# Performance work log

Hardware: AMD Instinct MI355X
Metric: run time of the kernel (lower is better)

## Reference

```python
"""Two layers of an interleaved hybrid diffusion / flow-matching backbone over latent tokens.

Layer i uses token mixer (i mod 2): 0 = bidirectional multi-scale retention (RetNet,
chunkwise-recurrent form), 1 = short gated convolution (LFM2 style). Every layer is followed
by a dense SwiGLU FFN. Each sub-layer is pre-RMSNorm with adaLN shift/scale/gate from SiLU(c)
for latent tokens, or from SiLU(c_ctx) for context tokens. The context is an un-noised prefix
that shares all layer weights. Context tokens read only context; latent tokens read context and latent.

Inputs:  x (BATCH, SEQ, D_MODEL), c (BATCH, D_MODEL), ctx (BATCH, CTX_LEN, D_MODEL),
         c_ctx (D_MODEL,), plus per-layer parameters.
Output:  latent stream (BATCH, SEQ, D_MODEL).
"""
import jax, jax.numpy as jnp
from jax import lax

D_MODEL = 1024
BATCH = 2
SEQ = 8192
DEPTH = 2

GRID_W = 64
CTX_LEN = 256
N_MIXERS = 2
RET_HEADS = 4
RET_QK_DIM = D_MODEL // RET_HEADS
RET_V_DIM = 2 * D_MODEL // RET_HEADS
RET_CHUNK = 128
DECAY_EXP_FWD = 5.0
DECAY_EXP_BWD = 5.5
ROPE_BASE = 10000.0
CONV_WIDTH = 3
FFN_HIDDEN = -(-8 * D_MODEL // (3 * 256)) * 256
N_RET_LAYERS = (DEPTH + N_MIXERS - 1) // N_MIXERS
N_CONV_LAYERS = DEPTH // N_MIXERS
EPS = 1e-6


def rms_norm(x, gain=None):
    xf = x.astype(jnp.float32)
    y = xf * lax.rsqrt(jnp.mean(xf * xf, axis=-1, keepdims=True) + EPS)
    if gain is not None:
        y = y * gain.astype(jnp.float32)
    return y.astype(x.dtype)


def ada_params(cond, w, b):
    return jnp.split(jax.nn.silu(cond) @ w + b, 6, axis=-1)


def modulate(x, shift, scale):
    return x * (1 + scale) + shift


def rope_1d(x, pos):
    n = x.shape[-1] // 2
    freqs = ROPE_BASE ** (-jnp.arange(n, dtype=jnp.float32) / n)
    ang = pos.astype(jnp.float32)[:, None] * freqs[None, :]
    cos, sin = jnp.cos(ang).astype(x.dtype), jnp.sin(ang).astype(x.dtype)
    x1, x2 = x[..., :n], x[..., n:]
    return jnp.concatenate([x1 * cos - x2 * sin, x1 * sin + x2 * cos], axis=-1)


def rope_2d(x, row, col):
    half = x.shape[-1] // 2
    return jnp.concatenate([rope_1d(x[..., :half], row), rope_1d(x[..., half:], col)], axis=-1)


def retention_log_decays():
    h = jnp.arange(RET_HEADS, dtype=jnp.float32)
    lg_f = jnp.log1p(-jnp.exp2(-DECAY_EXP_FWD - h))
    lg_b = jnp.log1p(-jnp.exp2(-DECAY_EXP_BWD - h))
    return lg_f, lg_b


def retention_chunk_scan(q, k, v, log_g, s0):
    """Forward-direction retention, chunkwise-recurrent form.
    q, k (B,H,L,dk), v (B,H,L,dv), log_g (H,), s0 (B,H,dk,dv) -> out (B,H,L,dv)."""
    bsz, nh, L, _ = q.shape
    dv = v.shape[-1]
    n_chunks = L // RET_CHUNK

    def to_chunks(t):
        return t.reshape(bsz, nh, n_chunks, RET_CHUNK, t.shape[-1]).transpose(2, 0, 1, 3, 4)

    idx = jnp.arange(RET_CHUNK, dtype=jnp.float32)
    diff = idx[:, None] - idx[None, :]
    decay_mat = jnp.where(diff[None] >= 0,
                          jnp.exp(jnp.maximum(diff, 0.0)[None] * log_g[:, None, None]), 0.0)
    q_dec = jnp.exp((idx[None, :] + 1.0) * log_g[:, None])[None, :, :, None]
    k_dec = jnp.exp((RET_CHUNK - 1.0 - idx[None, :]) * log_g[:, None])[None, :, :, None]
    chunk_dec = jnp.exp(RET_CHUNK * log_g)[None, :, None, None]

    def step(s, inp):
        qc, kc, vc = inp
        scores = jnp.einsum('bhid,bhjd->bhij', qc, kc) * decay_mat[None]
        intra = jnp.einsum('bhij,bhje->bhie', scores, vc)
        cross = jnp.einsum('bhid,bhde->bhie', qc * q_dec, s)
        s_new = s * chunk_dec + jnp.einsum('bhjd,bhje->bhde', kc * k_dec, vc)
        return s_new, intra + cross

    _, out = lax.scan(step, s0, (to_chunks(q), to_chunks(k), to_chunks(v)))
    return out.transpose(1, 2, 0, 3, 4).reshape(bsz, nh, L, dv)


def context_state(k, v, log_g, reverse):
    L = k.shape[2]
    j = jnp.arange(L, dtype=jnp.float32)
    dist = j if reverse else (L - 1.0) - j
    w = jnp.exp(dist[None, :] * log_g[:, None])
    return jnp.einsum('bhld,bhle->bhde', k * w[None, :, :, None], v)


def context_parallel(q, k, v, lg_f, lg_b):
    L = q.shape[2]
    idx = jnp.arange(L, dtype=jnp.float32)
    diff = idx[:, None] - idx[None, :]
    d_f = jnp.where(diff[None] >= 0, jnp.exp(jnp.maximum(diff, 0.0)[None] * lg_f[:, None, None]), 0.0)
    d_b = jnp.where(diff[None] <= 0, jnp.exp(jnp.maximum(-diff, 0.0)[None] * lg_b[:, None, None]), 0.0)
    scores = jnp.einsum('bhid,bhjd->bhij', q, k) * (d_f + d_b)[None]
    return jnp.einsum('bhij,bhje->bhie', scores, v)


def retention_output(o, g, w_o):
    bsz, nh, L, dv = o.shape
    o = o * lax.rsqrt(jnp.mean(o * o, axis=-1, keepdims=True) + EPS)
    o = o.transpose(0, 2, 1, 3).reshape(bsz, L, nh * dv).astype(g.dtype)
    return (jax.nn.silu(g) * o) @ w_o


def retention_mixer(ax, ac, w_qkvg, w_o, row, col, with_ctx_out):
    D = D_MODEL
    scale = RET_QK_DIM ** -0.5

    def heads(t, d):
        return t.reshape(t.shape[0], t.shape[1], RET_HEADS, d).transpose(0, 2, 1, 3).astype(jnp.float32)

    qx, kx, vx, gx = jnp.split(ax @ w_qkvg, [D, 2 * D, 4 * D], axis=-1)
    qx = rope_2d(heads(qx, RET_QK_DIM), row, col)
    kx = rope_2d(heads(kx, RET_QK_DIM), row, col) * scale
    vx = heads(vx, RET_V_DIM)

    if with_ctx_out:
        qc, kc, vc, gc = jnp.split(ac @ w_qkvg, [D, 2 * D, 4 * D], axis=-1)
    else:
        kc, vc = jnp.split(ac @ w_qkvg[:, D:4 * D], [D], axis=-1)
    kc = heads(kc, RET_QK_DIM) * scale
    vc = heads(vc, RET_V_DIM)

    lg_f, lg_b = retention_log_decays()
    s_f = context_state(kc, vc, lg_f, reverse=False)
    s_b = context_state(kc, vc, lg_b, reverse=True)

    o_f = retention_chunk_scan(qx, kx, vx, lg_f, s_f)
    o_b = jnp.flip(retention_chunk_scan(jnp.flip(qx, 2), jnp.flip(kx, 2), jnp.flip(vx, 2), lg_b, s_b), 2)
    yx = retention_output(o_f + o_b, gx, w_o)

    yc = None
    if with_ctx_out:
        yc = retention_output(context_parallel(heads(qc, RET_QK_DIM), kc, vc, lg_f, lg_b), gc, w_o)
    return yx, yc


def short_conv(u, w):
    return lax.conv_general_dilated(
        u, w[:, None, :].astype(u.dtype), window_strides=(1,),
        padding=[(CONV_WIDTH // 2, CONV_WIDTH // 2)],
        dimension_numbers=('NWC', 'WIO', 'NWC'), feature_group_count=u.shape[-1])


def conv_mixer(h, w_in, w_conv, w_out):
    b_gate, c_gate, xv = jnp.split(h @ w_in, 3, axis=-1)
    return (b_gate * short_conv(c_gate * xv, w_conv)) @ w_out


def swiglu(h, w1, w3, w2):
    return (jax.nn.silu(h @ w1) * (h @ w3)) @ w2


def setup_inputs(seed: int = 0) -> dict:
    key = jax.random.key(seed)
    ks = jax.random.split(key, 20)
    D, F = D_MODEL, FFN_HIDDEN
    nrm = jax.random.normal
    f32 = jnp.float32
    return {
        "x": nrm(ks[0], (BATCH, SEQ, D), f32),
        "c": nrm(ks[1], (BATCH, D), f32),
        "ctx": nrm(ks[2], (BATCH, CTX_LEN, D), f32),
        "c_ctx": nrm(ks[3], (D,), f32),
        "ada_w": nrm(ks[4], (DEPTH, D, 6 * D), f32) * (0.5 * D ** -0.5),
        "ada_b": nrm(ks[5], (DEPTH, 6 * D), f32) * 0.02,
        "norm_mix": 1.0 + 0.02 * nrm(ks[6], (DEPTH, D), f32),
        "norm_ffn": 1.0 + 0.02 * nrm(ks[7], (DEPTH, D), f32),
        "ret_w_qkvg": nrm(ks[8], (N_RET_LAYERS, D, 6 * D), f32) * D ** -0.5,
        "ret_w_o": nrm(ks[9], (N_RET_LAYERS, 2 * D, D), f32) * (2 * D) ** -0.5,
        "conv_w_in": nrm(ks[10], (N_CONV_LAYERS, D, 3 * D), f32) * D ** -0.5,
        "conv_w": nrm(ks[11], (N_CONV_LAYERS, CONV_WIDTH, D), f32) * CONV_WIDTH ** -0.5,
        "conv_w_out": nrm(ks[12], (N_CONV_LAYERS, D, D), f32) * D ** -0.5,
        "ffn_w1": nrm(ks[13], (DEPTH, D, F), f32) * D ** -0.5,
        "ffn_w3": nrm(ks[14], (DEPTH, D, F), f32) * D ** -0.5,
        "ffn_w2": nrm(ks[15], (DEPTH, F, D), f32) * F ** -0.5,
        "final_norm": 1.0 + 0.02 * nrm(ks[16], (D,), f32),
    }


def reference(x, c, ctx, c_ctx, ada_w, ada_b, norm_mix, norm_ffn, ret_w_qkvg, ret_w_o,
              conv_w_in, conv_w, conv_w_out, ffn_w1, ffn_w3, ffn_w2, final_norm):
    T = x.shape[1]
    rows = T // GRID_W
    row = jnp.repeat(jnp.arange(rows, dtype=jnp.int32), GRID_W)
    col = jnp.tile(jnp.arange(GRID_W, dtype=jnp.int32), rows)

    hx, hc = x, ctx
    for i in range(DEPTH):
        mixer = i % N_MIXERS
        ctx_needed = any(j % N_MIXERS == 0 for j in range(i + 1, DEPTH))
        sh1, sc1, g1, sh2, sc2, g2 = [t[:, None, :] for t in ada_params(c, ada_w[i], ada_b[i])]
        ax = modulate(rms_norm(hx, norm_mix[i]), sh1, sc1)
        if mixer == 0 or ctx_needed:
            csh1, csc1, cg1, csh2, csc2, cg2 = ada_params(c_ctx, ada_w[i], ada_b[i])
            ac = modulate(rms_norm(hc, norm_mix[i]), csh1, csc1)

        if mixer == 0:
            r = i // N_MIXERS
            yx, yc = retention_mixer(ax, ac, ret_w_qkvg[r], ret_w_o[r], row, col, ctx_needed)
        else:
            r = i // N_MIXERS
            yx = conv_mixer(ax, conv_w_in[r], conv_w[r], conv_w_out[r])
            yc = conv_mixer(ac, conv_w_in[r], conv_w[r], conv_w_out[r]) if ctx_needed else None

        hx = hx + g1 * yx
        fx = modulate(rms_norm(hx, norm_ffn[i]), sh2, sc2)
        hx = hx + g2 * swiglu(fx, ffn_w1[i], ffn_w3[i], ffn_w2[i])

        if ctx_needed:
            hc = hc + cg1 * yc
            fc = modulate(rms_norm(hc, norm_ffn[i]), csh2, csc2)
            hc = hc + cg2 * swiglu(fc, ffn_w1[i], ffn_w3[i], ffn_w2[i])

    return rms_norm(hx, final_norm)
```

## Files before the change

### kernel.hip

```cpp
#include <hip/hip_runtime.h>
#include <cstdio>
#include <cstdint>

#define LAS __attribute__((address_space(3)))
#define GAS __attribute__((address_space(1)))
typedef unsigned short bf16;
typedef short bf16x8 __attribute__((ext_vector_type(8)));
typedef float f32x4 __attribute__((ext_vector_type(4)));
typedef float f32x2 __attribute__((ext_vector_type(2)));
typedef unsigned u32x4 __attribute__((ext_vector_type(4)));
typedef unsigned u32x2 __attribute__((ext_vector_type(2)));

__device__ __forceinline__ int opaque(int v) { asm volatile("" : "+v"(v)); return v; }
constexpr int D = 1024, BATCH = 2, SEQ = 8192, M = BATCH * SEQ, CTXL = 256, MC = BATCH * CTXL, NH = 4, DK = 256, DV = 512, FF = 2816, NQ = 6 * D;
constexpr int SC = 512, NSC = SEQ / SC;
constexpr float EPS = 1e-6f;
constexpr int NWAVES = 8, NTHR = 512;

constexpr size_t MiB = 1u << 20, HMiB = 1u << 19;
constexpr size_t WS_CTL = 0, CTL_ZERO_BYTES = 1 * MiB;
constexpr size_t CTL_ADA = 65536;
constexpr size_t WS_MISC = 1 * MiB;
constexpr size_t MS_ROPE = WS_MISC;
constexpr size_t MS_RSTDX = MS_ROPE + 65536;
// ... 23 lines not shown
constexpr size_t WS_CU = 93 * MiB, WS_CB = 125 * MiB, WS_ACV = 157 * MiB;
constexpr size_t WS_W13_0 = 181 * MiB;
constexpr size_t WS_WCI = 203 * MiB;
constexpr size_t WS_W13_1 = 215 * MiB;
constexpr size_t WS_END = 256 * MiB;

namespace pg8 {
typedef unsigned short bf16_t;
constexpr int BM = 256, BK = 64, HALF = 128, HTB = HALF * BK * 2, STAGE_BYTES = 8 * HTB, NXCD = 8, WGM = 8;
__host__ __device__ __forceinline__ int lds_byte(int r, int c) { const int st = (r >> 4) * 2 + (c >> 5), rr = r & 15, cc = c & 31, ob = rr * 64 + cc * 2; return st * 1024 + (ob ^ (((ob >> 9) & 1) << 5)); }
__host__ __device__ __forceinline__ void stage_rc(int b, int& R, int& C) { const int st = b / 1024, sb = b % 1024, swz = sb ^ (((sb >> 9) & 1) << 5); R = (st >> 1) * 16 + swz / 64; C = (st & 1) * 32 + (swz % 64) / 2; }
__host__ __device__ __forceinline__ int perm32(int rho) { const int n = rho >> 4, i = rho & 15; return 8 * (i >> 2) + 4 * n + (i & 3); }
struct Unit { int pm, pn; };
struct Gemm { const bf16_t* A; const bf16_t* Bt; int M, N, K; size_t bstride; };
struct StaticOrder {
    int nM, nN, nwg, G, c;
    __host__ __device__ void init(int M_, int N_, int G_, int c_) { nM = M_ / BM; nN = N_ / BM; nwg = nM * nN; G = G_; c = c_; }
    __host__ __device__ bool next(int i, Unit& u) const {
        const long L = (long)i * G + c; if (L >= nwg) return false;
        int wgid = (int)L; { const int q = nwg / NXCD, r = nwg % NXCD, xcd = wgid % NXCD, off = wgid / NXCD; wgid = (xcd < r ? xcd * (q + 1) : r * (q + 1) + (xcd - r) * q) + off; }
        const int nig = WGM * nN, gid = wgid / nig, fm = gid * WGM, gsz = (nM - fm) < WGM ? (nM - fm) : WGM;
        u.pm = fm + ((wgid % nig) % gsz); u.pn = (wgid % nig) / gsz; return true;
    }
    __device__ __forceinline__ void a_ready(const Unit&) const {}
    __device__ __forceinline__ void done(const Unit&) const {}
};
struct OneUnit { int pm, pn; bool have;
    __device__ __forceinline__ bool next(int i, Unit& u) const { if (i != 0 || !have) return false; u.pm = pm; u.pn = pn; return true; }
    __device__ __forceinline__ void a_ready(const Unit&) const {}
    __device__ __forceinline__ void done(const Unit&) const {}
};
template <class Epi, class Sched, bool ALIGN_EPI, bool SP2, bool SWAP>
__device__ __forceinline__ void gemm_phase(LAS unsigned char* lds, const Gemm g, const Sched& S, const Epi& E, const int tid) {
    const int wid = __builtin_amdgcn_readfirstlane(tid >> 6), lane = tid & 63, wr = wid >> 2, wc = wid & 3, fr = lane & 15, fq = lane >> 4;
    const int K = g.K, nt = K / BK;
    unsigned voffA[2], voffB[2];
#pragma unroll
    for (int i = 0; i < 2; ++i) { int R, C; stage_rc(tid * 16 + i * 8192, R, C); const int Rp = (R & ~31) + perm32(R & 31);
        voffA[i] = (unsigned)((SWAP ? Rp : R) * K + C) * 2u; voffB[i] = (unsigned)((SWAP ? R : Rp) * K + C) * 2u; }
    const size_t kstep = (size_t)(BK * 2);
    const size_t hstep = (size_t)HALF * K * 2;
    const size_t tstep = 2 * hstep;
    const unsigned ldsw = (unsigned)wid * 1024u;
    const int aoff = lds_byte(wr * 64 + fr, fq * 8), boff = lds_byte(wc * 32 + fr, fq * 8);
#define PG8_SA(b, h) (((b) * 2 + (h)) * HTB)
#define PG8_SB(b, h) ((4 + (b) * 2 + (h)) * HTB)
#define PG8_STAGE(bufoff, gbase, voff) do { _Pragma("unroll") for (int _i = 0; _i < 2; ++_i) \
        __builtin_amdgcn_global_load_lds((const unsigned*)((const char*)(gbase) + (voff)[_i]), (LAS unsigned*)(lds + (bufoff) + ldsw + _i * 8192), 16, 0, 0); } while (0)
#define PG8_LDA(dst, b, h) do { _Pragma("unroll") for (int m = 0; m < 4; ++m) _Pragma("unroll") for (int k = 0; k < 2; ++k) dst[m][k] = *(const LAS bf16x8*)(lds + PG8_SA(b, h) + aoff + m * 2048 + k * 1024); } while (0)
#define PG8_LDB(dst, b, h) do { _Pragma("unroll") for (int n = 0; n < 2; ++n) _Pragma("unroll") for (int k = 0; k < 2; ++k) dst[n][k] = *(const LAS bf16x8*)(lds + PG8_SB(b, h) + boff + n * 2048 + k * 1024); } while (0)
#define PG8_MMA(ai, bj, At, Bt) do { __builtin_amdgcn_s_setprio(1); _Pragma("unroll") for (int m = 0; m < 4; ++m) _Pragma("unroll") for (int n = 0; n < 2; ++n) _Pragma("unroll") for (int k = 0; k < 2; ++k) \
        acc[ai][bj][m][n] = SWAP ? __builtin_amdgcn_mfma_f32_16x16x32_bf16(At[m][k], Bt[n][k], acc[ai][bj][m][n], 0, 0, 0) \
                                 : __builtin_amdgcn_mfma_f32_16x16x32_bf16(Bt[n][k], At[m][k], acc[ai][bj][m][n], 0, 0, 0); __builtin_amdgcn_s_setprio(0); } while (0)
#define PG8_WAIT_V(n) asm volatile("s_waitcnt vmcnt(" #n ")" ::: "memory")
#define PG8_WAIT_L(n) asm volatile("s_waitcnt lgkmcnt(" #n ")" ::: "memory")
#define PG8_BAR __builtin_amdgcn_s_barrier()
#define PG8_SCHED __builtin_amdgcn_sched_barrier(0)
    Unit cur, nxt; int ui = 0;
    if (!S.next(0, cur)) return;
    f32x4 acc[2][2][4][2];
#pragma unroll
    for (int a = 0; a < 2; ++a)
#pragma unroll
        for (int b = 0; b < 2; ++b)
#pragma unroll
            for (int m = 0; m < 4; ++m)
#pragma unroll
                for (int n = 0; n < 2; ++n) acc[a][b][m][n] = (f32x4){0.f, 0.f, 0.f, 0.f};
    bf16x8 At[4][2], B0[2][2], B1[2][2];
    const char* cA = (const char*)g.A + (size_t)cur.pm * tstep; const char* cB = (const char*)g.Bt + (size_t)cur.pn * tstep + (cur.pm >= 32 ? g.bstride : 0);
    S.a_ready(cur);
    if constexpr (SP2) {
        PG8_STAGE(PG8_SB(0, 0), cB, voffB); PG8_STAGE(PG8_SB(0, 1), cB + hstep, voffB); PG8_STAGE(PG8_SA(0, 0), cA, voffA); PG8_STAGE(PG8_SA(0, 1), cA + hstep, voffA);
        if (wr == 1) PG8_BAR;
        PG8_WAIT_V(2); PG8_BAR;
        PG8_STAGE(PG8_SB(1, 0), cB + kstep, voffB); PG8_STAGE(PG8_SA(1, 0), cA + kstep, voffA); PG8_STAGE(PG8_SB(1, 1), cB + hstep + kstep, voffB);
        PG8_WAIT_V(6); PG8_BAR;
// ... 13 lines not shown
            const char* a2 = last ? nA : cA + (size_t)(t + 2) * kstep; const char* b2 = last ? nB : cB + (size_t)(t + 2) * kstep;
            const char* a3 = a2 + kstep; const char* b3 = b2 + kstep;
            if (last && has_next) S.a_ready(nxt);
            if constexpr (SP2) {
            PG8_LDB(B0, 0, 0); PG8_LDB(B1, 0, 1); PG8_SCHED; PG8_LDA(At, 0, 0); PG8_STAGE(PG8_SA(1, 1), a1 + hstep, voffA);
            PG8_WAIT_V(8); PG8_WAIT_L(0); PG8_BAR; PG8_MMA(0, 0, At, B0); PG8_MMA(0, 1, At, B1); PG8_BAR; PG8_SCHED;
            PG8_LDA(At, 0, 1); PG8_STAGE(PG8_SB(0, 0), b2, voffB); PG8_STAGE(PG8_SB(0, 1), b2 + hstep, voffB); PG8_STAGE(PG8_SA(0, 0), a2, voffA);
            PG8_WAIT_V(8); PG8_WAIT_L(0); PG8_BAR; PG8_MMA(1, 0, At, B0); PG8_MMA(1, 1, At, B1); PG8_BAR; PG8_SCHED;
            PG8_LDB(B0, 1, 0); PG8_LDB(B1, 1, 1); PG8_SCHED; PG8_LDA(At, 1, 0); PG8_STAGE(PG8_SA(0, 1), a2 + hstep, voffA);
            PG8_WAIT_V(8); PG8_WAIT_L(0); PG8_BAR; PG8_MMA(0, 0, At, B0); PG8_MMA(0, 1, At, B1); PG8_BAR; PG8_SCHED;
            PG8_LDA(At, 1, 1); PG8_STAGE(PG8_SB(1, 0), b3, voffB); PG8_STAGE(PG8_SB(1, 1), b3 + hstep, voffB); PG8_STAGE(PG8_SA(1, 0), a3, voffA);
            PG8_WAIT_V(8); PG8_WAIT_L(0); PG8_BAR; PG8_MMA(1, 0, At, B0); PG8_MMA(1, 1, At, B1); PG8_BAR; PG8_SCHED;
            } else {
            PG8_LDB(B0, 0, 0); PG8_SCHED; PG8_LDA(At, 0, 0); PG8_STAGE(PG8_SA(1, 1), a1 + hstep, voffA);
            PG8_WAIT_L(8); PG8_BAR; PG8_WAIT_L(0); PG8_MMA(0, 0, At, B0); PG8_BAR; PG8_SCHED;
            PG8_LDB(B1, 0, 1); PG8_STAGE(PG8_SB(0, 0), b2, voffB);
            PG8_BAR; PG8_WAIT_L(0); PG8_MMA(0, 1, At, B1); PG8_BAR;
            PG8_LDA(At, 0, 1); PG8_STAGE(PG8_SA(0, 0), a2, voffA);
            PG8_BAR; PG8_WAIT_L(0); PG8_MMA(1, 0, At, B0); PG8_BAR; PG8_SCHED;
            PG8_STAGE(PG8_SB(0, 1), b2 + hstep, voffB);
            PG8_WAIT_V(6); PG8_BAR; PG8_MMA(1, 1, At, B1); PG8_BAR;
            PG8_LDB(B0, 1, 0); PG8_SCHED; PG8_LDA(At, 1, 0); PG8_STAGE(PG8_SA(0, 1), a2 + hstep, voffA);
            PG8_WAIT_L(8); PG8_BAR; PG8_WAIT_L(0); PG8_MMA(0, 0, At, B0); PG8_BAR; PG8_SCHED;
            PG8_LDB(B1, 1, 1); PG8_STAGE(PG8_SB(1, 0), b3, voffB);
            PG8_BAR; PG8_WAIT_L(0); PG8_MMA(0, 1, At, B1); PG8_BAR;
            PG8_LDA(At, 1, 1); PG8_STAGE(PG8_SA(1, 0), a3, voffA);
            PG8_BAR; PG8_WAIT_L(0); PG8_MMA(1, 0, At, B0); PG8_BAR; PG8_SCHED;
            PG8_STAGE(PG8_SB(1, 1), b3 + hstep, voffB);
            PG8_WAIT_V(6); PG8_BAR; PG8_MMA(1, 1, At, B1); PG8_BAR;
            }
        }
        if constexpr (ALIGN_EPI) { if (wr == 0) PG8_BAR; }
        E(acc, cur, wr, wc, fr, fq, ui); S.done(cur);
        if (!has_next) break;
#pragma unroll
        for (int a = 0; a < 2; ++a)
#pragma unroll
            for (int b = 0; b < 2; ++b)
#pragma unroll
                for (int m = 0; m < 4; ++m)
#pragma unroll
                    for (int n = 0; n < 2; ++n) acc[a][b][m][n] = (f32x4){0.f, 0.f, 0.f, 0.f};
        cur = nxt; cA = nA; cB = nB; ++ui;
        if constexpr (ALIGN_EPI) { if (wr == 1) PG8_BAR; }
    }
    PG8_WAIT_V(0);
    if constexpr (!ALIGN_EPI) { if (wr == 0) PG8_BAR; }
    PG8_BAR;
#undef PG8_SA
#undef PG8_SB
#undef PG8_STAGE
#undef PG8_LDA
#undef PG8_LDB
#undef PG8_MMA
#undef PG8_WAIT_V
#undef PG8_WAIT_L
#undef PG8_BAR
#undef PG8_SCHED
}
}

#define RLX_AGENT __ATOMIC_RELAXED, __HIP_MEMORY_SCOPE_AGENT
#define LDS_WAIT() asm volatile("s_waitcnt lgkmcnt(0)" ::: "memory")
typedef __bf16 hbf16x2 __attribute__((ext_vector_type(2)));
__device__ __forceinline__ unsigned pk2(float lo, float hi) { const f32x2 v = {lo, hi}; return __builtin_bit_cast(unsigned, __builtin_convertvector(v, hbf16x2)); }
__device__ __forceinline__ unsigned f2bf(float f) { return pk2(f, 0.f) & 0xffffu; }
__device__ __forceinline__ float bf2f(unsigned h) { return __builtin_bit_cast(float, h << 16); }
__device__ __forceinline__ float bflo(unsigned w) { return __builtin_bit_cast(float, w << 16); }
__device__ __forceinline__ float bfhi(unsigned w) { return __builtin_bit_cast(float, w & 0xffff0000u); }
__device__ __forceinline__ float siluf(float x) { return x * __builtin_amdgcn_rcpf(1.0f + __builtin_amdgcn_exp2f(-1.44269504089f * x)); }
__device__ __forceinline__ float wave_sum(float v) {
#pragma unroll
    for (int o = 1; o < 64; o <<= 1) v += __shfl_xor(v, o);
    return v;
}
__device__ __forceinline__ u32x4 pack8(const f32x4 a, const f32x4 b) { u32x4 w; w.x = pk2(a[0], a[1]); w.y = pk2(a[2], a[3]); w.z = pk2(b[0], b[1]); w.w = pk2(b[2], b[3]); return w; }

using pg8::Unit;
typedef f32x4 Acc[2][2][4][2];
struct EpiQKG {
    bf16* Q; bf16* K; bf16* G; const float* rstd; const float* bias;
// ... 281 lines not shown
    asm volatile("s_waitcnt vmcnt(0)" ::: "memory");
    __syncthreads();
    if (threadIdx.x == 0) {
        unsigned* bar = b.bar;
        __builtin_amdgcn_s_waitcnt(0);
        unsigned nloc = b.st[0], nx = b.st[1];
        if (nloc == 0u) { xcd_barrier_complete(bar, b.x, nloc, nx); b.st[0] = nloc; b.st[1] = nx; }
        const unsigned old = xb_add(&bar[XB_XSUB(b.x)], 1u);
        const unsigned gen = old / nloc;
        if (old + 1u == (gen + 1u) * nloc) {
            __builtin_amdgcn_fence(__ATOMIC_RELEASE, "agent");
            asm volatile("s_waitcnt vmcnt(0)" ::: "memory");
            const unsigned og = xb_add(&bar[XB_TOP], 1u);
            const unsigned tg = og / nx;
            if (og + 1u == (tg + 1u) * nx) xb_add(&bar[XB_TOPGEN], 1u);
            else XB_SPIN(xb_ld(&bar[XB_TOPGEN]) == tg, bar);
            __builtin_amdgcn_fence(__ATOMIC_ACQUIRE, "agent");
            xb_add(&bar[XB_XGEN(b.x)], 1u);
            asm volatile("s_waitcnt vmcnt(0)" ::: "memory");
        } else {
            XB_SPIN(xb_ld(&bar[XB_XGEN(b.x)]) == gen, bar);
            __builtin_amdgcn_fence(__ATOMIC_ACQUIRE, "agent");
            asm volatile("s_waitcnt vmcnt(0)" ::: "memory");
        }
    }
    __syncthreads();
}

enum { IN_X = 0, IN_C, IN_CTX, IN_CCTX, IN_ADAW, IN_ADAB, IN_NMIX, IN_NFFN, IN_WQKVG, IN_WO, IN_WCI, IN_CW, IN_WCO, IN_W1, IN_W3, IN_W2, IN_FN, N_IN };
struct Args { const float* in[N_IN]; float* out; unsigned char* ws; int ph_lo, ph_hi; };
constexpr int CW_BAR = 4096;
constexpr int LDS_BYTES = 163840, MISC_OFF = 163712;
constexpr int NPH = 13;
#ifndef G1SEL
#define G1SEL 7
#endif
#ifndef PHMASK
#define PHMASK 0xFFFF
#endif

__device__ __forceinline__ void transpose_item(const float* W, int Nsrc, int K, bf16* WT, int k0, int n_src0, int dst_row0, LAS float* scr, int lane) {
#pragma unroll
    for (int i = 0; i < 32; ++i) { const int kk = 2 * i + (lane >> 5); scr[kk * 33 + (lane & 31)] = W[(size_t)(k0 + kk) * Nsrc + n_src0 + (lane & 31)]; }
    LDS_WAIT(); asm volatile("" ::: "memory");
    const int c = lane & 7;
#pragma unroll
    for (int j = 0; j < 4; ++j) { const int n = (lane >> 3) + 8 * j; const LAS float* s = scr + (8 * c) * 33 + n;
        u32x4 o; o.x = pk2(s[0 * 33], s[1 * 33]); o.y = pk2(s[2 * 33], s[3 * 33]); o.z = pk2(s[4 * 33], s[5 * 33]); o.w = pk2(s[6 * 33], s[7 * 33]);
        *(u32x4*)(WT + (size_t)(dst_row0 + n) * K + k0 + 8 * c) = o; }
    LDS_WAIT(); asm volatile("" ::: "memory");
}
__device__ __forceinline__ void transpose_item_scaled(const float* W, int Nsrc, bf16* WT0, bf16* WT1, int k0, int n_src0, int dst_row0, LAS float* scr, const LAS float* tab, float& a0, float& a1, int lane) {
    LAS float* s0 = scr; LAS float* s1 = scr + 64 * 33;
#pragma unroll
    for (int i = 0; i < 32; ++i) { const int kk = 2 * i + (lane >> 5); const float w = W[(size_t)(k0 + kk) * Nsrc + n_src0 + (lane & 31)];
        s0[kk * 33 + (lane & 31)] = w * tab[k0 + kk]; s1[kk * 33 + (lane & 31)] = w * tab[1024 + k0 + kk]; a0 += w * tab[2048 + k0 + kk]; a1 += w * tab[3072 + k0 + kk]; }
    LDS_WAIT(); asm volatile("" ::: "memory");
    const int c = lane & 7;
#pragma unroll
    for (int j = 0; j < 4; ++j) { const int n = (lane >> 3) + 8 * j; const LAS float* p0 = s0 + (8 * c) * 33 + n; const LAS float* p1 = s1 + (8 * c) * 33 + n;
        u32x4 o; o.x = pk2(p0[0 * 33], p0[1 * 33]); o.y = pk2(p0[2 * 33], p0[3 * 33]); o.z = pk2(p0[4 * 33], p0[5 * 33]); o.w = pk2(p0[6 * 33], p0[7 * 33]);
        *(u32x4*)(WT0 + (size_t)(dst_row0 + n) * D + k0 + 8 * c) = o;
        o.x = pk2(p1[0 * 33], p1[1 * 33]); o.y = pk2(p1[2 * 33], p1[3 * 33]); o.z = pk2(p1[4 * 33], p1[5 * 33]); o.w = pk2(p1[6 * 33], p1[7 * 33]);
        *(u32x4*)(WT1 + (size_t)(dst_row0 + n) * D + k0 + 8 * c) = o; }
    LDS_WAIT(); asm volatile("" ::: "memory");
}
// ... 110 lines not shown
    extern __shared__ __attribute__((aligned(16))) unsigned char lds_raw[];
    LAS unsigned char* lds = (LAS unsigned char*)lds_raw;
    volatile LAS unsigned* MISC = (volatile LAS unsigned*)(lds + MISC_OFF);
    const int tid0 = threadIdx.x, wave = __builtin_amdgcn_readfirstlane(tid0 >> 6);
    const int G = gridDim.x, bx = blockIdx.x;
    const int vcu = (G % 8 == 0) ? (bx % 8) * (G / 8) + bx / 8 : bx;
    const int gw = vcu * NWAVES + wave, NGW = G * NWAVES;
    unsigned char* ws = args.ws;
    unsigned* ctl = (unsigned*)(ws + WS_CTL);
    float* ADA = (float*)(ws + CTL_ADA);
    float* ROPE = (float*)(ws + MS_ROPE); float* RSTDX = (float*)(ws + MS_RSTDX); float* RSTDC = (float*)(ws + MS_RSTDC);
    float* BIAS1 = (float*)(ws + MS_BIAS1); float* BIAS3 = (float*)(ws + MS_BIAS3); float* BIAS5 = (float*)(ws + MS_BIAS5);
    float* SSQ = (float*)(ws + WS_SSQ);
    bf16* WQKVG = (bf16*)(ws + WS_WQKVG); bf16* WO = (bf16*)(ws + WS_WO); bf16* WCI = (bf16*)(ws + WS_WCI); bf16* WCO = (bf16*)(ws + WS_WCO);
    bf16* W13[2] = {(bf16*)(ws + WS_W13_0), (bf16*)(ws + WS_W13_1)};
    bf16* XB = (bf16*)(ws + WS_XB); bf16* QB = (bf16*)(ws + WS_Q); bf16* KB = (bf16*)(ws + WS_K); bf16* VT = (bf16*)(ws + WS_VT);
    bf16* SFB = (bf16*)(ws + WS_SF); bf16* SBB = (bf16*)(ws + WS_SB); bf16* KC = (bf16*)(ws + WS_KC); bf16* VCT = (bf16*)(ws + WS_VCT); bf16* ACB = (bf16*)(ws + WS_ACB);
    bf16* HID = (bf16*)(ws + WS_HID); bf16* CU = (bf16*)(ws + WS_CU); bf16* CB = (bf16*)(ws + WS_CB); bf16* ACV = (bf16*)(ws + WS_ACV);
    bf16* GB = (bf16*)args.out;
    const float* x = args.in[IN_X];

    for (int u = tid0; u < (LDS_BYTES - 131072) / 4; u += NTHR) ((LAS unsigned*)(lds + 131072))[u] = 0u;
    __syncthreads();
    const bool multi = (args.ph_hi - args.ph_lo) > 1;
    XcdBarrier bar; bar.bar = ctl + CW_BAR; bar.x = 0; bar.st = nullptr;
    if (multi) bar = xcd_barrier_post(ctl + CW_BAR, MISC + 8);

#ifndef PROBE_DUP
#define PROBE_DUP -1
#endif
#ifndef SSVAR
#define SSVAR 0
#endif
    for (int ph0 = args.ph_lo, rep = 0; ph0 < args.ph_hi; ) {
        const int ph = ph0; if (ph == PROBE_DUP && rep == 0) { rep = 1; } else { rep = 0; ++ph0; }
        const int tid = opaque((int)threadIdx.x), lane = tid & 63;
        switch (ph) {
        case 0: if (PHMASK & (1<<0)) {
            { LAS float* sl = (LAS float*)(lds + 131072); LAS f32x4* red = (LAS f32x4*)lds;
              for (int i = tid; i < 3 * D; i += NTHR) { const int r = i >> 10, k = i & (D - 1); sl[i] = siluf(r < 2 ? args.in[IN_C][r * D + k] : args.in[IN_CCTX][k]); }
              __syncthreads();
              for (int it = bx; it < 256; it += G) {
                  const int l = it >> 7, c0 = (it & 127) * 48, cg = tid % 12, kg = tid / 12;
                  if (tid < 504) {
                      const float* W = args.in[IN_ADAW] + (size_t)l * D * NQ + c0 + 4 * cg;
                      f32x4 a0 = {0.f, 0.f, 0.f, 0.f}, a1 = a0, a2 = a0;
#pragma unroll 5
                      for (int k = kg; k < D; k += 42) { const f32x4 w = *(const f32x4*)(W + (size_t)k * NQ); a0 += w * sl[k]; a1 += w * sl[D + k]; a2 += w * sl[2 * D + k]; }
                      red[(kg * 12 + cg) * 3 + 0] = a0; red[(kg * 12 + cg) * 3 + 1] = a1; red[(kg * 12 + cg) * 3 + 2] = a2;
                  }
                  __syncthreads();
                  if (tid < 36) { const int cg2 = tid / 3, r = tid % 3; f32x4 t = *(const f32x4*)(args.in[IN_ADAB] + l * NQ + c0 + 4 * cg2);
                      for (int q = 0; q < 42; ++q) t += red[(q * 12 + cg2) * 3 + r];
                      *(f32x4*)(ADA + (l * 3 + r) * NQ + c0 + 4 * cg2) = t; }
                  __syncthreads();
              }
            }
            { constexpr int I_QKVG = 16 * 96, I_WO = 32 * 16, I_W2 = 44 * 16, I_WCO = 16 * 16;
              constexpr int NIT = I_QKVG + I_WO + 2 * I_W2 + I_WCO;
              f32x4 d0, d1;
              for (int it = gw; it < NIT; it += NGW) {
                  int r = it;
                  if (r < I_QKVG) { const int kb = r / 96, nb = r % 96; tr64<false>(args.in[IN_WQKVG], NQ, D, WQKVG, nullptr, kb * 64, map_qkvg(nb * 64), nb * 64, nullptr, d0, d1, lane); continue; } r -= I_QKVG;
                  if (r < I_WO) { const int kb = r / 16, nb = r % 16; tr64<false>(args.in[IN_WO], D, 2048, WO, nullptr, kb * 64, nb * 64, nb * 64, nullptr, d0, d1, lane); continue; } r -= I_WO;
                  if (r < 2 * I_W2) { const int l = r / I_W2; r %= I_W2; const int kb = r / 16, nb = r % 16;
                      tr64<false>(args.in[IN_W2] + (size_t)l * FF * D, D, FF, (bf16*)(ws + (l ? WS_W2_1 : WS_W2_0)), nullptr, kb * 64, nb * 64, nb * 64, nullptr, d0, d1, lane); continue; } r -= 2 * I_W2;
                  { const int kb = r / 16, nb = r % 16; tr64<false>(args.in[IN_WCO], D, D, WCO, nullptr, kb * 64, nb * 64, nb * 64, nullptr, d0, d1, lane); }
              }
            }
        } break;
        case 1: if (PHMASK & (1<<1)) {
            const float* gain = args.in[IN_NMIX];
            for (int it = 4 * gw; it < 6144; it += 4 * NGW) biasrows<4>(WQKVG + (size_t)it * D, ADA, 0, 2, BIAS1 + it, lane);
            const bool hasctx = vcu < 192;
            const bool isv = vcu >= 64; const int tl = isv ? vcu - 64 : vcu, rb = tl & 7, cbk = tl >> 3, row0 = 64 * rb, col0 = 128 * cbk;
            const int wt0 = (isv ? 4096 : 1024) + col0;
            if (hasctx) {
                modrows<8>(args.in[IN_CTX] + (size_t)(row0 + 8 * wave) * D, gain, ADA + 2 * NQ + D, ACB + (size_t)(row0 + 8 * wave) * D, RSTDC + row0 + 8 * wave, lane);
                biasrows<8>(WQKVG + (size_t)(wt0 + 16 * wave) * D, ADA, 2, 3, BIAS1 + wt0 + 16 * wave, lane);
                biasrows<8>(WQKVG + (size_t)(wt0 + 16 * wave + 8) * D, ADA, 2, 3, BIAS1 + wt0 + 16 * wave + 8, lane);
                asm volatile("s_waitcnt vmcnt(0)" ::: "memory");
                __syncthreads();
            }
            if (hasctx && wave < 4) {
                const int wr2 = wave >> 1, wc2 = wave & 1, fr = lane & 15, fq = lane >> 4;
                const bf16* ap = ACB + (size_t)(row0 + 32 * wr2 + fr) * D + 8 * fq; const bf16* bp = WQKVG + (size_t)(wt0 + 64 * wc2 + fr) * D + 8 * fq;
                f32x4 acc[2][4];
#pragma unroll
                for (int m = 0; m < 2; ++m)
#pragma unroll
                    for (int n = 0; n < 4; ++n) acc[m][n] = (f32x4){0.f, 0.f, 0.f, 0.f};
                for (int k4 = 0; k4 < 32; k4 += 4) {
                    bf16x8 af[4][2], bfg[4][4];
#pragma unroll
                    for (int ks = 0; ks < 4; ++ks) {
#pragma unroll
                        for (int m = 0; m < 2; ++m) af[ks][m] = *(const bf16x8*)(ap + (size_t)(16 * m) * D + 32 * (k4 + ks));
#pragma unroll
                        for (int n = 0; n < 4; ++n) bfg[ks][n] = *(const bf16x8*)(bp + (size_t)(16 * n) * D + 32 * (k4 + ks)); }
#pragma unroll
                    for (int ks = 0; ks < 4; ++ks)
#pragma unroll
                        for (int m = 0; m < 2; ++m)
#pragma unroll
                            for (int n = 0; n < 4; ++n) acc[m][n] = isv ? __builtin_amdgcn_mfma_f32_16x16x32_bf16(af[ks][m], bfg[ks][n], acc[m][n], 0, 0, 0) : __builtin_amdgcn_mfma_f32_16x16x32_bf16(bfg[ks][n], af[ks][m], acc[m][n], 0, 0, 0);
                }
                const int b = rb >> 2;
                if (!isv) {
#pragma unroll
                    for (int m = 0; m < 2; ++m) { const int r = row0 + 32 * wr2 + 16 * m + fr; const float rs = RSTDC[r];
#pragma unroll
                        for (int n = 0; n < 4; ++n) { const int c = col0 + 64 * wc2 + 16 * n + 4 * fq; const f32x4 o = (acc[m][n] * rs + *(const f32x4*)(BIAS1 + 2 * NQ + 1024 + c)) * 0.0625f;
                            u32x2 w; w.x = pk2(o[0], o[1]); w.y = pk2(o[2], o[3]); *(u32x2*)(KC + (size_t)r * D + c) = w; } }
                } else {
#pragma unroll
                    for (int m = 0; m < 2; ++m) { const int t0 = row0 + 32 * wr2 + 16 * m + 4 * fq; const f32x4 rs = *(const f32x4*)(RSTDC + t0);
#pragma unroll
                        for (int n = 0; n < 4; ++n) { const int c = col0 + 64 * wc2 + 16 * n + fr, h = c >> 9, e = c & 511; const f32x4 o = acc[m][n] * rs + BIAS1[2 * NQ + 4096 + c];
                            u32x2 w; w.x = pk2(o[0], o[1]); w.y = pk2(o[2], o[3]); *(u32x2*)(VCT + (size_t)((b * NH + h) * DV + e) * CTXL + (t0 & (CTXL - 1))) = w; } }
                }
            } else {
                const int wk = hasctx ? vcu * 4 + (wave - 4) : 768 + (vcu - 192) * 8 + wave, NWK = 192 * 4 + (G - 192) * 8;
                if (!(SSVAR == 11 && PROBE_DUP == 1 && rep == 1)) for (int r = 4 * wk; r < M; r += 4 * NWK) modrows<4>(x + (size_t)r * D, gain, ADA + (r >> 13) * NQ + D, XB + (size_t)r * D, RSTDX + r, lane);
            }
        } break;
        case 2: if (PHMASK & (1<<2)) {
            if (G1SEL & 1) { pg8::Gemm g{XB, WQKVG, M, 4096, D, 0}; pg8::StaticOrder S; S.init(M, 4096, G, bx);
              EpiQKG E{QB, KB, GB, RSTDX, BIAS1};
              pg8::gemm_phase<EpiQKG, pg8::StaticOrder, true, true, false>(lds, g, S, E, tid); }
            { pg8::Gemm g{XB, WQKVG + (size_t)4096 * D, M, 2048, D, 0}; pg8::StaticOrder S; S.init(M, 2048, G, bx);
              EpiVT E{VT, RSTDX, BIAS1 + 4096, SEQ, 32, -1};
              pg8::gemm_phase<EpiVT, pg8::StaticOrder, true, true, true>(lds, g, S, E, tid); }
        } break;
        case 3: if (PHMASK & (1<<3)) {
            constexpr int KP = 136, BUFB = (64 + 128) * KP * 2;
            for (int u = bx; u < 256; u += G) {
                const int dir = u & 1, bh = (u >> 1) & 7, dkt = (u >> 4) & 3, dvt = u >> 6, b = bh >> 2, h = bh & 3, dk0 = 64 * dkt, dv0 = 128 * dvt;
                const float lg = __builtin_amdgcn_logf(1.0f - __builtin_amdgcn_exp2f(-(dir ? 5.5f : 5.0f) - (float)h)), g128 = __builtin_amdgcn_exp2f(128.0f * lg);
                __syncthreads();
                if (wave >= 4) {
                    const int pt = tid - 256;
                    float wK[4];
#pragma unroll
                    for (int p = 0; p < 4; ++p) { const int t = 32 * p + (pt >> 3); wK[p] = __builtin_amdgcn_exp2f((float)(dir ? t : 127 - t) * lg); }
                    u32x4 kr0[4], vr0[8], kr1[4], vr1[8], kr2[4], vr2[8];
#define SSP_LOAD(step, kr, vr) do { const int s_ = (step); const bool ic_ = s_ < 2; const int c_ = ic_ ? (dir ? 1 - s_ : s_) : (dir ? 65 - s_ : s_ - 2); const int t_ = opaque(pt); \
                        const bf16* ks_ = (ic_ ? KC + (size_t)(b * CTXL + c_ * 128) * D : KB + (size_t)(b * SEQ + c_ * 128) * D) + h * DK + dk0; \
                        const int ld_ = ic_ ? CTXL : 128; const bf16* vs_ = ic_ ? VCT + (size_t)(bh * DV + dv0) * CTXL + c_ * 128 : VT + ((size_t)((bh * 64 + c_) * DV + dv0)) * 128; \
                        _Pragma("unroll") for (int p = 0; p < 4; ++p) kr[p] = *(const u32x4*)(ks_ + (unsigned)((32 * p + (t_ >> 3)) * D + 8 * (t_ & 7))); \
                        _Pragma("unroll") for (int q = 0; q < 8; ++q) vr[q] = *(const u32x4*)(vs_ + (unsigned)(((t_ >> 4) + 16 * q) * ld_ + 8 * (t_ & 15))); } while (0)
#define SSP_WRITE(bufi, kr, vr) do { LAS bf16* kt_ = (LAS bf16*)(lds + (bufi) * BUFB); LAS bf16* vt_ = kt_ + 64 * KP; const int t_ = opaque(pt); \
                        _Pragma("unroll") for (int p = 0; p < 4; ++p) { float f_[8]; unpack8(kr[p], f_); const int c8_ = t_ & 7, tt_ = 32 * p + (t_ >> 3), pos_ = (((tt_ >> 3) ^ c8_) << 3) | (tt_ & 7); \
                            _Pragma("unroll") for (int e = 0; e < 8; ++e) kt_[(8 * c8_ + e) * KP + pos_] = (bf16)f2bf(f_[e] * wK[p]); } \
                        _Pragma("unroll") for (int q = 0; q < 8; ++q) *(LAS u32x4*)(vt_ + ((t_ >> 4) + 16 * q) * KP + 8 * (t_ & 15)) = vr[q]; } while (0)
#define SSP_STEP(s, krN, vrN, krF, vrF) do { const int s__ = (s); if (s__ < 62) { if (s__ + 3 <= 61) SSP_LOAD(s__ + 3, krF, vrF); if (s__ + 1 <= 61) SSP_WRITE((s__ + 1) & 1, krN, vrN); __syncthreads(); } } while (0)
                    SSP_LOAD(0, kr0, vr0); SSP_LOAD(1, kr1, vr1); SSP_LOAD(2, kr2, vr2); SSP_WRITE(0, kr0, vr0); __syncthreads();
                    for (int s3 = 0; s3 < 63; s3 += 3) { SSP_STEP(s3, kr1, vr1, kr0, vr0); SSP_STEP(s3 + 1, kr2, vr2, kr1, vr1); SSP_STEP(s3 + 2, kr0, vr0, kr2, vr2); }
// ... 265 lines not shown
```

Baseline: 1.279 ms.

## Fuse context RMSNorm/modulation into context K/V projection and rebalance phase-1 work

The context K/V projection now reads raw fp32 context and applies gain*(1+scale) on the fly while staging A tiles into LDS. It accumulates the row sum-of-squares for the RMS scale and folds the shift term into a per-column bias computed from the staged weights, which removes the separate context modrows and biasrows passes. Latent-row normalization is redistributed so every workgroup takes a fixed share (P1_RW rows per wave), and the gemm setup recomputes lane-dependent offsets after each epilogue to relieve register pressure. The probe duplication path is removed. The cost is more LDS traffic and extra barriers inside the context GEMM loop.

```diff
diff --git a/kernel.hip b/kernel.hip
--- a/kernel.hip
+++ b/kernel.hip
@@ -79,17 +79,19 @@
 };
 template <class Epi, class Sched, bool ALIGN_EPI, bool SP2, bool SWAP>
 __device__ __forceinline__ void gemm_phase(LAS unsigned char* lds, const Gemm g, const Sched& S, const Epi& E, const int tid) {
-    const int wid = __builtin_amdgcn_readfirstlane(tid >> 6), lane = tid & 63, wr = wid >> 2, wc = wid & 3, fr = lane & 15, fq = lane >> 4;
+    const int wid = __builtin_amdgcn_readfirstlane(tid >> 6), wr = wid >> 2, wc = wid & 3;
+    int lane = tid & 63, fr = lane & 15, fq = lane >> 4;
     const int K = g.K, nt = K / BK;
-    unsigned voffA[2], voffB[2];
-#pragma unroll
-    for (int i = 0; i < 2; ++i) { int R, C; stage_rc(tid * 16 + i * 8192, R, C); const int Rp = (R & ~31) + perm32(R & 31);
-        voffA[i] = (unsigned)((SWAP ? Rp : R) * K + C) * 2u; voffB[i] = (unsigned)((SWAP ? R : Rp) * K + C) * 2u; }
+    unsigned voffA[2], voffB[2]; int aoff, boff;
+#define PG8_SETUP() do { const int t_ = opaque(tid); lane = t_ & 63; fr = lane & 15; fq = lane >> 4; \
+        _Pragma("unroll") for (int i = 0; i < 2; ++i) { int R, C; stage_rc(t_ * 16 + i * 8192, R, C); const int Rp = (R & ~31) + perm32(R & 31); \
+            voffA[i] = (unsigned)((SWAP ? Rp : R) * K + C) * 2u; voffB[i] = (unsigned)((SWAP ? R : Rp) * K + C) * 2u; } \
+        aoff = lds_byte(wr * 64 + fr, fq * 8); boff = lds_byte(wc * 32 + fr, fq * 8); } while (0)
+    PG8_SETUP();
     const size_t kstep = (size_t)(BK * 2);
     const size_t hstep = (size_t)HALF * K * 2;
     const size_t tstep = 2 * hstep;
     const unsigned ldsw = (unsigned)wid * 1024u;
-    const int aoff = lds_byte(wr * 64 + fr, fq * 8), boff = lds_byte(wc * 32 + fr, fq * 8);
 #define PG8_SA(b, h) (((b) * 2 + (h)) * HTB)
 #define PG8_SB(b, h) ((4 + (b) * 2 + (h)) * HTB)
 #define PG8_STAGE(bufoff, gbase, voff) do { _Pragma("unroll") for (int _i = 0; _i < 2; ++_i) \
@@ -169,6 +171,7 @@
         }
         if constexpr (ALIGN_EPI) { if (wr == 0) PG8_BAR; }
         E(acc, cur, wr, wc, fr, fq, ui); S.done(cur);
+        PG8_SETUP();
         if (!has_next) break;
 #pragma unroll
         for (int a = 0; a < 2; ++a)
@@ -184,6 +187,7 @@
     PG8_WAIT_V(0);
     if constexpr (!ALIGN_EPI) { if (wr == 0) PG8_BAR; }
     PG8_BAR;
+#undef PG8_SETUP
 #undef PG8_SA
 #undef PG8_SB
 #undef PG8_STAGE
@@ -531,6 +535,10 @@
 constexpr int CW_BAR = 4096;
 constexpr int LDS_BYTES = 163840, MISC_OFF = 163712;
 constexpr int NPH = 13;
+#ifndef P1_RW
+#define P1_RW 5
+#endif
+#define P1_R1 (16384 - 2048 * P1_RW)
 #ifndef G1SEL
 #define G1SEL 7
 #endif
@@ -707,8 +715,8 @@
 #ifndef SSVAR
 #define SSVAR 0
 #endif
-    for (int ph0 = args.ph_lo, rep = 0; ph0 < args.ph_hi; ) {
-        const int ph = ph0; if (ph == PROBE_DUP && rep == 0) { rep = 1; } else { rep = 0; ++ph0; }
+    for (int ph0 = args.ph_lo; ph0 < args.ph_hi; ) {
+        const int ph = ph0++; constexpr int rep = 0;
         const int tid = opaque((int)threadIdx.x), lane = tid & 63;
         switch (ph) {
         case 0: if (PHMASK & (1<<0)) {
@@ -746,58 +754,77 @@
         } break;
         case 1: if (PHMASK & (1<<1)) {
             const float* gain = args.in[IN_NMIX];
-            for (int it = 4 * gw; it < 6144; it += 4 * NGW) biasrows<4>(WQKVG + (size_t)it * D, ADA, 0, 2, BIAS1 + it, lane);
             const bool hasctx = vcu < 192;
             const bool isv = vcu >= 64; const int tl = isv ? vcu - 64 : vcu, rb = tl & 7, cbk = tl >> 3, row0 = 64 * rb, col0 = 128 * cbk;
             const int wt0 = (isv ? 4096 : 1024) + col0;
             if (hasctx) {
-                modrows<8>(args.in[IN_CTX] + (size_t)(row0 + 8 * wave) * D, gain, ADA + 2 * NQ + D, ACB + (size_t)(row0 + 8 * wave) * D, RSTDC + row0 + 8 * wave, lane);
-                biasrows<8>(WQKVG + (size_t)(wt0 + 16 * wave) * D, ADA, 2, 3, BIAS1 + wt0 + 16 * wave, lane);
-                biasrows<8>(WQKVG + (size_t)(wt0 + 16 * wave + 8) * D, ADA, 2, 3, BIAS1 + wt0 + 16 * wave + 8, lane);
-                asm volatile("s_waitcnt vmcnt(0)" ::: "memory");
+                LAS float* wt_ = (LAS float*)lds; LAS float* sh_ = wt_ + D; LAS float* rs_ = (LAS float*)(lds + 8192); LAS float* bs_ = rs_ + 64;
+                LAS unsigned char* abuf = lds + 16384; LAS unsigned char* bbuf = lds + 16384 + 2 * 9216;
+                for (int k = tid; k < D; k += NTHR) { wt_[k] = gain[k] * (1.0f + ADA[2 * NQ + D + k]); sh_[k] = ADA[2 * NQ + k]; }
                 __syncthreads();
-            }
-            if (hasctx && wave < 4) {
-                const int wr2 = wave >> 1, wc2 = wave & 1, fr = lane & 15, fq = lane >> 4;
-                const bf16* ap = ACB + (size_t)(row0 + 32 * wr2 + fr) * D + 8 * fq; const bf16* bp = WQKVG + (size_t)(wt0 + 64 * wc2 + fr) * D + 8 * fq;
-                f32x4 acc[2][4];
+                const int arow = tid >> 3, aseg = tid & 7, brow = tid >> 2, bseg = tid & 3;
+                const float* ap = args.in[IN_CTX] + (size_t)(row0 + arow) * D + 8 * aseg; const bf16* bp = WQKVG + (size_t)(wt0 + brow) * D + 16 * bseg;
+                const int w4 = wave & 3, wr2 = wave >> 2, fr = lane & 15, fq = lane >> 4;
+                const unsigned awr = (unsigned)(arow * 144 + aseg * 16), bwr = (unsigned)(brow * 144 + bseg * 32);
+                const unsigned ard = (unsigned)((32 * wr2 + fr) * 144 + fq * 16), brd = (unsigned)((32 * w4 + fr) * 144 + fq * 16);
+                f32x4 a_r[2][2]; u32x4 b_r[2][2]; float ssq = 0.f, bsum = 0.f;
+                f32x4 acc[2][2];
 #pragma unroll
                 for (int m = 0; m < 2; ++m)
 #pragma unroll
-                    for (int n = 0; n < 4; ++n) acc[m][n] = (f32x4){0.f, 0.f, 0.f, 0.f};
-                for (int k4 = 0; k4 < 32; k4 += 4) {
-                    bf16x8 af[4][2], bfg[4][4];
-#pragma unroll
-                    for (int ks = 0; ks < 4; ++ks) {
-#pragma unroll
-                        for (int m = 0; m < 2; ++m) af[ks][m] = *(const bf16x8*)(ap + (size_t)(16 * m) * D + 32 * (k4 + ks));
-#pragma unroll
-                        for (int n = 0; n < 4; ++n) bfg[ks][n] = *(const bf16x8*)(bp + (size_t)(16 * n) * D + 32 * (k4 + ks)); }
-#pragma unroll
-                    for (int ks = 0; ks < 4; ++ks)
+                    for (int n = 0; n < 2; ++n) acc[m][n] = (f32x4){0.f, 0.f, 0.f, 0.f};
+#pragma unroll
+                for (int c = 0; c < 2; ++c) { a_r[c][0] = *(const f32x4*)(ap + 64 * c); a_r[c][1] = *(const f32x4*)(ap + 64 * c + 4); b_r[c][0] = *(const u32x4*)(bp + 64 * c); b_r[c][1] = *(const u32x4*)(bp + 64 * c + 8); }
+#pragma unroll 1
+                for (int c2 = 0; c2 < 16; c2 += 2)
+#pragma unroll
+                for (int cur = 0; cur < 2; ++cur) { const int c = c2 + cur;
+                    { const int k0 = 64 * c + 8 * aseg; const f32x4 w0 = *(const LAS f32x4*)(wt_ + k0), w1 = *(const LAS f32x4*)(wt_ + k0 + 4); const f32x4 x0 = a_r[cur][0], x1 = a_r[cur][1];
+                      ssq += (x0[0] * x0[0] + x0[1] * x0[1]) + (x0[2] * x0[2] + x0[3] * x0[3]) + (x1[0] * x1[0] + x1[1] * x1[1]) + (x1[2] * x1[2] + x1[3] * x1[3]);
+                      *(LAS u32x4*)(abuf + cur * 9216 + awr) = pack8(x0 * w0, x1 * w1); }
+                    { const int kb = 64 * c + 16 * bseg;
+#pragma unroll
+                      for (int h = 0; h < 2; ++h) { float f[8]; unpack8(b_r[cur][h], f); const f32x4 s0 = *(const LAS f32x4*)(sh_ + kb + 8 * h), s1 = *(const LAS f32x4*)(sh_ + kb + 8 * h + 4);
+                          bsum += (f[0] * s0[0] + f[1] * s0[1]) + (f[2] * s0[2] + f[3] * s0[3]) + (f[4] * s1[0] + f[5] * s1[1]) + (f[6] * s1[2] + f[7] * s1[3]);
+                          *(LAS u32x4*)(bbuf + cur * 18432 + bwr + 16 * h) = b_r[cur][h]; } }
+                    if (c + 2 < 16) { a_r[cur][0] = *(const f32x4*)(ap + 64 * (c + 2)); a_r[cur][1] = *(const f32x4*)(ap + 64 * (c + 2) + 4); b_r[cur][0] = *(const u32x4*)(bp + 64 * (c + 2)); b_r[cur][1] = *(const u32x4*)(bp + 64 * (c + 2) + 8); }
+                    __syncthreads();
+#pragma unroll
+                    for (int ks = 0; ks < 2; ++ks) { bf16x8 af[2], bfg[2];
+#pragma unroll
+                        for (int m = 0; m < 2; ++m) af[m] = *(const LAS bf16x8*)(abuf + cur * 9216 + ard + m * (16 * 144) + ks * 64);
+#pragma unroll
+                        for (int n = 0; n < 2; ++n) bfg[n] = *(const LAS bf16x8*)(bbuf + cur * 18432 + brd + n * (16 * 144) + ks * 64);
 #pragma unroll
                         for (int m = 0; m < 2; ++m)
 #pragma unroll
-                            for (int n = 0; n < 4; ++n) acc[m][n] = isv ? __builtin_amdgcn_mfma_f32_16x16x32_bf16(af[ks][m], bfg[ks][n], acc[m][n], 0, 0, 0) : __builtin_amdgcn_mfma_f32_16x16x32_bf16(bfg[ks][n], af[ks][m], acc[m][n], 0, 0, 0);
+                            for (int n = 0; n < 2; ++n) acc[m][n] = isv ? __builtin_amdgcn_mfma_f32_16x16x32_bf16(af[m], bfg[n], acc[m][n], 0, 0, 0) : __builtin_amdgcn_mfma_f32_16x16x32_bf16(bfg[n], af[m], acc[m][n], 0, 0, 0); }
                 }
+                { float t = ssq; t += __shfl_xor(t, 1); t += __shfl_xor(t, 2); t += __shfl_xor(t, 4); if (aseg == 0) rs_[arow] = 1.0f / sqrtf(t * (1.0f / D) + EPS);
+                  float u_ = bsum; u_ += __shfl_xor(u_, 1); u_ += __shfl_xor(u_, 2); if (bseg == 0) bs_[brow] = u_; }
+                __syncthreads();
                 const int b = rb >> 2;
                 if (!isv) {
 #pragma unroll
-                    for (int m = 0; m < 2; ++m) { const int r = row0 + 32 * wr2 + 16 * m + fr; const float rs = RSTDC[r];
-#pragma unroll
-                        for (int n = 0; n < 4; ++n) { const int c = col0 + 64 * wc2 + 16 * n + 4 * fq; const f32x4 o = (acc[m][n] * rs + *(const f32x4*)(BIAS1 + 2 * NQ + 1024 + c)) * 0.0625f;
-                            u32x2 w; w.x = pk2(o[0], o[1]); w.y = pk2(o[2], o[3]); *(u32x2*)(KC + (size_t)r * D + c) = w; } }
+                    for (int m = 0; m < 2; ++m) { const int rl = 32 * wr2 + 16 * m + fr; const float rsd = rs_[rl];
+#pragma unroll
+                        for (int n = 0; n < 2; ++n) { const int cl = 32 * w4 + 16 * n + 4 * fq; const f32x4 bb = *(const LAS f32x4*)(bs_ + cl);
+                            const f32x4 o = (acc[m][n] * rsd + bb) * 0.0625f;
+                            u32x2 w; w.x = pk2(o[0], o[1]); w.y = pk2(o[2], o[3]); *(u32x2*)(KC + (size_t)(row0 + rl) * D + col0 + cl) = w; } }
                 } else {
 #pragma unroll
-                    for (int m = 0; m < 2; ++m) { const int t0 = row0 + 32 * wr2 + 16 * m + 4 * fq; const f32x4 rs = *(const f32x4*)(RSTDC + t0);
-#pragma unroll
-                        for (int n = 0; n < 4; ++n) { const int c = col0 + 64 * wc2 + 16 * n + fr, h = c >> 9, e = c & 511; const f32x4 o = acc[m][n] * rs + BIAS1[2 * NQ + 4096 + c];
-                            u32x2 w; w.x = pk2(o[0], o[1]); w.y = pk2(o[2], o[3]); *(u32x2*)(VCT + (size_t)((b * NH + h) * DV + e) * CTXL + (t0 & (CTXL - 1))) = w; } }
+                    for (int m = 0; m < 2; ++m) { const int tl0 = 32 * wr2 + 16 * m + 4 * fq; const f32x4 rs = *(const LAS f32x4*)(rs_ + tl0);
+#pragma unroll
+                        for (int n = 0; n < 2; ++n) { const int cl = 32 * w4 + 16 * n + fr, c = col0 + cl, h = c >> 9, e = c & 511; const f32x4 o = acc[m][n] * rs + bs_[cl];
+                            u32x2 w; w.x = pk2(o[0], o[1]); w.y = pk2(o[2], o[3]); *(u32x2*)(VCT + (size_t)((b * NH + h) * DV + e) * CTXL + ((row0 + tl0) & (CTXL - 1))) = w; } }
                 }
+                biasrows<4>(WQKVG + (size_t)(4 * (vcu * 8 + wave)) * D, ADA, 0, 2, BIAS1 + 4 * (vcu * 8 + wave), lane);
             } else {
-                const int wk = hasctx ? vcu * 4 + (wave - 4) : 768 + (vcu - 192) * 8 + wave, NWK = 192 * 4 + (G - 192) * 8;
-                if (!(SSVAR == 11 && PROBE_DUP == 1 && rep == 1)) for (int r = 4 * wk; r < M; r += 4 * NWK) modrows<4>(x + (size_t)r * D, gain, ADA + (r >> 13) * NQ + D, XB + (size_t)r * D, RSTDX + r, lane);
-            }
+                const int wk = (vcu - 192) * 8 + wave, NWK = (G - 192) * 8;
+                for (int r = 4 * wk; r < P1_R1; r += 4 * NWK) modrows<4>(x + (size_t)r * D, gain, ADA + (r >> 13) * NQ + D, XB + (size_t)r * D, RSTDX + r, lane);
+            }
+            { const int r = P1_R1 + 4 * (vcu * 8 + wave); modrows<4>(x + (size_t)r * D, gain, ADA + (r >> 13) * NQ + D, XB + (size_t)r * D, RSTDX + r, lane); }
+            if constexpr (P1_RW > 4) { const int r = P1_R1 + 8192 + (P1_RW - 4) * (vcu * 8 + wave); modrows<P1_RW - 4>(x + (size_t)r * D, gain, ADA + (r >> 13) * NQ + D, XB + (size_t)r * D, RSTDX + r, lane); }
         } break;
         case 2: if (PHMASK & (1<<2)) {
             if (G1SEL & 1) { pg8::Gemm g{XB, WQKVG, M, 4096, D, 0}; pg8::StaticOrder S; S.init(M, 4096, G, bx);
```

Measured after the change: 1.261 ms. Within noise of the previous version (-1.4%).
